# Optimization experiments

Hardware: AMD Instinct MI355X
Metric: run time of the kernel (lower is better)

Reference implementation:

```python
import math
import jax, jax.numpy as jnp
from jax import lax
import numpy as np

D_MODEL = 1024
BATCH = 32
SEQ = 256
DEPTH = 4
DEC_BATCH = 4
DEC_SEQ = 2048
PAST_LEN = 512

GRID_W = 64
NA_HEADS = 8
NA_DH = 64
NA_ROWS = 8
NA_COLS = 16
NA_QCOL_BLOCK = 16
NA_KCOL_BLOCK = 32
DIFF_HEADS = 4
DIFF_DH = 64
RET_HEADS = 8
RET_DH = 64
RET_CHUNK = 128
LRU_WIDTH = 512
LRU_BLOCKS = 8
LRU_CONV = 4
LRU_C = 8.0
N_BRANCH = 4
BRANCH_W = 512
D_FF = 4 * D_MODEL
ROPE_BASE = 10000.0
QUERY_BLOCK = 128
EPS = 1e-6
NEG_INF = -1e30

NA_W = NA_HEADS * NA_DH
DIFF_QK_W = 2 * DIFF_HEADS * DIFF_DH
DIFF_V_W = DIFF_HEADS * 2 * DIFF_DH
RET_W = RET_HEADS * RET_DH
IN_WIDTHS = (NA_W, NA_W, NA_W, DIFF_QK_W, DIFF_QK_W, DIFF_V_W, RET_W, RET_W, RET_W, RET_W, LRU_WIDTH, LRU_WIDTH, N_BRANCH * D_MODEL)
IN_WIDTH = sum(IN_WIDTHS)


def rmsnorm(x, g):
    xf = x.astype(jnp.float32)
    y = xf * lax.rsqrt(jnp.mean(jnp.square(xf), axis=-1, keepdims=True) + EPS)
    return (y * g.astype(jnp.float32)).astype(x.dtype)


def modulation(cond, ada_w, ada_b):
    m = jax.nn.silu(cond) @ ada_w + ada_b
    return [part[:, None, :] for part in jnp.split(m, 6, axis=-1)]


def split_cols(z):
    outs = []
    start = 0
    for w in IN_WIDTHS:
        outs.append(z[..., start:start + w])
        start += w
    return outs


def split_heads(z, n_heads):
    b, t, _ = z.shape
    return z.reshape(b, t, n_heads, -1).transpose(0, 2, 1, 3)


def merge_heads(z):
    b, h, t, d = z.shape
    return z.transpose(0, 2, 1, 3).reshape(b, t, h * d)


def diff_qk_heads(z):
    b, t, _ = z.shape
    return z.reshape(b, t, 2, DIFF_HEADS, DIFF_DH).transpose(0, 2, 3, 1, 4)


def axial_angles(n, dim):
    t = jnp.arange(n)
    quarter = dim // 4
    inv = ROPE_BASE ** (-jnp.arange(quarter, dtype=jnp.float32) / quarter)
    ang_r = (t // GRID_W).astype(jnp.float32)[:, None] * inv
    ang_c = (t % GRID_W).astype(jnp.float32)[:, None] * inv
    return ang_r, ang_c


def rotate(x, ang):
    x1, x2 = jnp.split(x, 2, axis=-1)
    cos = jnp.cos(ang).astype(x.dtype)
    sin = jnp.sin(ang).astype(x.dtype)
    return jnp.concatenate([x1 * cos - x2 * sin, x2 * cos + x1 * sin], axis=-1)


def axial_rope(x, ang_r, ang_c):
    xr, xc = jnp.split(x, 2, axis=-1)
    return jnp.concatenate([rotate(xr, ang_r), rotate(xc, ang_c)], axis=-1)


def dense_attention(q, k, v):
    b, h, nq, d = q.shape
    nb = nq // QUERY_BLOCK
    scale = d ** -0.5
    qb = q.reshape(b, h, nb, QUERY_BLOCK, d).transpose(2, 0, 1, 3, 4)

    def one_block(qi):
        s = jnp.einsum('bhqd,bhkd->bhqk', qi, k).astype(jnp.float32) * scale
        p = jax.nn.softmax(s, axis=-1).astype(v.dtype)
        return jnp.einsum('bhqk,bhkd->bhqd', p, v)

    o = lax.map(one_block, qb)
    return o.transpose(1, 2, 0, 3, 4).reshape(b, h, nq, d)


def diff_attention(q, k, v, lam):
    b, _, h, nq, d = q.shape
    nb = nq // QUERY_BLOCK
    scale = d ** -0.5
    qb = q.reshape(b, 2, h, nb, QUERY_BLOCK, d).transpose(3, 0, 1, 2, 4, 5)

    def one_block(qi):
        s = jnp.einsum('bchqd,bchkd->bchqk', qi, k).astype(jnp.float32) * scale
        p = jax.nn.softmax(s, axis=-1)
        a = (p[:, 0] - lam * p[:, 1]).astype(v.dtype)
        return jnp.einsum('bhqk,bhkd->bhqd', a, v)

    o = lax.map(one_block, qb)
    return o.transpose(1, 2, 0, 3, 4).reshape(b, h, nq, v.shape[-1])


def neighbourhood_attention(q, k, v, k_ctx, v_ctx, rpb):
    b, h, n, d = q.shape
    rows = n // GRID_W
    kr = min(NA_ROWS, rows)
    ncb = GRID_W // NA_QCOL_BLOCK
    nloc = kr * NA_KCOL_BLOCK
    scale = d ** -0.5
    qcol = np.arange(GRID_W).reshape(ncb, NA_QCOL_BLOCK)
    kc0 = np.clip(np.arange(ncb) * NA_QCOL_BLOCK - NA_COLS // 2, 0, GRID_W - NA_KCOL_BLOCK)
    kcol = kc0[:, None] + np.arange(NA_KCOL_BLOCK)[None, :]
    cstart = np.clip(qcol - NA_COLS // 2, 0, GRID_W - NA_COLS)
    col_ok = jnp.asarray((kcol[:, None, :] >= cstart[:, :, None]) & (kcol[:, None, :] < cstart[:, :, None] + NA_COLS))
    dc_idx = np.clip(kcol[:, None, :] - qcol[:, :, None] + NA_COLS - 1, 0, 2 * NA_COLS - 2)
    bias_cols = rpb[:, :, dc_idx]
    kg = k.reshape(b, h, rows, GRID_W, d)
    vg = v.reshape(b, h, rows, GRID_W, d)
    qg = q.reshape(b, h, rows, ncb, NA_QCOL_BLOCK, d).transpose(2, 0, 1, 3, 4, 5)

    def one_row(args):
        r, qr = args
        rs = jnp.clip(r - kr // 2, 0, rows - kr)
        k_win = lax.dynamic_slice_in_dim(kg, rs, kr, axis=2)[:, :, :, kcol].transpose(0, 1, 3, 2, 4, 5)
        v_win = lax.dynamic_slice_in_dim(vg, rs, kr, axis=2)[:, :, :, kcol].transpose(0, 1, 3, 2, 4, 5)
        dr = rs + jnp.arange(kr) - r + NA_ROWS - 1
        bias = bias_cols[:, dr].transpose(0, 2, 3, 1, 4).astype(jnp.float32)
        s_loc = jnp.einsum('bhjqd,bhjikd->bhjqik', qr, k_win).astype(jnp.float32) * scale + bias
        s_loc = jnp.where(col_ok[:, :, None, :], s_loc, NEG_INF)
        s_ctx = jnp.einsum('bhjqd,bhpd->bhjqp', qr, k_ctx).astype(jnp.float32) * scale
        s = jnp.concatenate([s_loc.reshape(b, h, ncb, NA_QCOL_BLOCK, nloc), s_ctx], axis=-1)
        p = jax.nn.softmax(s, axis=-1).astype(v.dtype)
        o_loc = jnp.einsum('bhjqn,bhjnd->bhjqd', p[..., :nloc], v_win.reshape(b, h, ncb, nloc, d))
        o_ctx = jnp.einsum('bhjqp,bhpd->bhjqd', p[..., nloc:], v_ctx)
        return o_loc + o_ctx

    o = lax.map(one_row, (jnp.arange(rows), qg))
    return o.transpose(1, 2, 0, 3, 4, 5).reshape(b, h, n, d)


def retention_chunkwise(q, k, v, log_g, s0, include_diag):
    b, h, t, _ = q.shape
    dv = v.shape[-1]
    nc = t // RET_CHUNK
    f32 = jnp.float32
    pos = jnp.arange(RET_CHUNK, dtype=f32)
    rel = pos[:, None] - pos[None, :]
    mask = rel >= 0 if include_diag else rel > 0
    lg = log_g.astype(f32)
    dmat = jnp.where(mask, jnp.exp(jnp.where(mask, rel, 0.0) * lg[:, None, None]), 0.0)
    xi = jnp.exp((pos + 1.0) * lg[:, None])[..., None]
    zeta = jnp.exp((RET_CHUNK - 1.0 - pos) * lg[:, None])[..., None]
    g_chunk = jnp.exp(RET_CHUNK * lg)[:, None, None]

    def chunks(z):
        return z.astype(f32).reshape(b, h, nc, RET_CHUNK, -1).transpose(2, 0, 1, 3, 4)

    def step(s, qkv):
        qc, kc, vc = qkv
        inner = jnp.einsum('bhnd,bhmd->bhnm', qc, kc) * dmat
        o = jnp.einsum('bhnm,bhme->bhne', inner, vc) + jnp.einsum('bhnd,bhde->bhne', qc, s) * xi
        s = g_chunk * s + jnp.einsum('bhmd,bhme->bhde', kc * zeta, vc)
        return s, o

    s_fin, o = lax.scan(step, s0.astype(f32), (chunks(q), chunks(k), chunks(v)))
    return o.transpose(1, 2, 0, 3, 4).reshape(b, h, t, dv), s_fin


def retention_bidir(q, k, v, lg_f, lg_b, s_f0, s_b0):
    o_f, s_f = retention_chunkwise(q, k, v, lg_f, s_f0, True)
    o_b, s_b = retention_chunkwise(q[:, :, ::-1], k[:, :, ::-1], v[:, :, ::-1], lg_b, s_b0, False)
    return o_f + o_b[:, :, ::-1], s_f, s_b


def centred_dwconv(x, w, bias):
    ch = x.shape[-1]
    y = lax.conv_general_dilated(x, w[:, None, :].astype(x.dtype), window_strides=(1,),
                                 padding=[((LRU_CONV - 1) // 2, LRU_CONV // 2)],
                                 dimension_numbers=('NWC', 'WIO', 'NWC'), feature_group_count=ch)
    return y + bias


def rglru_gates(x, wa, ba, wx, bx, lam):
    b, t, w = x.shape
    xf = x.astype(jnp.float32)
    xb = xf.reshape(b, t, LRU_BLOCKS, -1)
    r = jax.nn.sigmoid(jnp.einsum('btnd,nde->btne', xb, wa.astype(jnp.float32)).reshape(b, t, w) + ba.astype(jnp.float32))
    i = jax.nn.sigmoid(jnp.einsum('btnd,nde->btne', xb, wx.astype(jnp.float32)).reshape(b, t, w) + bx.astype(jnp.float32))
    log_a = -LRU_C * r * jax.nn.softplus(-lam.astype(jnp.float32))
    a = jnp.exp(log_a)
    u = jnp.sqrt(-jnp.expm1(2.0 * log_a)) * (i * xf)
    return a, u


def linear_scan(a, u, h0):
    u = u.at[:, 0].add(a[:, 0] * h0.astype(jnp.float32))

    def combine(left, right):
        a_l, u_l = left
        a_r, u_r = right
        return a_l * a_r, a_r * u_l + u_r

    _, hs = lax.associative_scan(combine, (a, u), axis=1)
    return hs


def rglru_bidir(x, p_fwd, p_bwd, h_f0, h_b0):
    a, u = rglru_gates(x, *p_fwd)
    h_f = linear_scan(a, u, h_f0)
    a, u = rglru_gates(x[:, ::-1], *p_bwd)
    h_b = linear_scan(a, u, h_b0)
    return h_f + h_b[:, ::-1], h_f[:, -1], h_b[:, -1]


def merge_branches(ys, gate_logits, w_branch, w_out):
    y = jnp.stack(ys, axis=-2)
    proj = jnp.einsum('btkw,kwd->btkd', y, w_branch)
    g = jax.nn.sigmoid(gate_logits.reshape(gate_logits.shape[:-1] + (N_BRANCH, D_MODEL)))
    return jnp.sum(g * proj, axis=-2) @ w_out


# ... rest of the reference not shown
```

## Files before the change

kernel.hip:

```cpp
#include <hip/hip_runtime.h>
#include <hip/hip_cooperative_groups.h>
#include <cstdio>
namespace cg = cooperative_groups;

#ifndef ONE_LAUNCH
#define ONE_LAUNCH 1
#endif

typedef unsigned short bf16_t;
using bf16x8 = __attribute__((ext_vector_type(8))) short;
using bf16x4 = __attribute__((ext_vector_type(4))) short;
using f32x4 = __attribute__((ext_vector_type(4))) float;
using u32x4 = __attribute__((ext_vector_type(4))) unsigned;
#define DI __device__ __forceinline__
#define MFMA16(a, b, c) __builtin_amdgcn_mfma_f32_16x16x32_bf16((a), (b), (c), 0, 0, 0)

struct P {
  const float* in[44];
  float* out;
  char* ws;
};

constexpr int D = 1024, NCTX = 8192;
constexpr int ZLD = 4160;
// ... 3 lines not shown

constexpr size_t WS_WIN = 0;
constexpr size_t WS_WBR = WS_WIN + (size_t)10240 * 1024 * 2;
constexpr size_t WS_WOUT = WS_WBR + (size_t)1024 * 2048 * 2;
constexpr size_t WS_W1 = WS_WOUT + (size_t)1024 * 1024 * 2;
constexpr size_t WS_W2 = WS_W1 + (size_t)4096 * 1024 * 2;
constexpr size_t WS_WLRU = WS_W2 + (size_t)4096 * 1024 * 2;
constexpr size_t WS_CKNA = WS_WLRU + (size_t)32 * 4096 * 2;
constexpr size_t WS_CVNA = WS_CKNA + (size_t)4 * 262144 * 2;
constexpr size_t WS_CKDF = WS_CVNA + (size_t)4 * 262144 * 2;
constexpr size_t WS_CVDF = WS_CKDF + (size_t)4 * 262144 * 2;
constexpr size_t WS_MOD = WS_CVDF + (size_t)4 * 262144 * 2;
constexpr size_t WS_H = WS_MOD + (size_t)4 * 5 * 6144 * 4;
constexpr size_t WS_Y4 = WS_H + (size_t)16384 * 1024 * 2;
constexpr size_t WS_VTNA = WS_Y4 + (size_t)16384 * 2048 * 2;
constexpr size_t WS_VTDF = WS_VTNA + (size_t)16384 * 512 * 2;
constexpr size_t WS_VTRT = WS_VTDF + (size_t)16384 * 512 * 2;
constexpr size_t WS_KTRT = WS_VTRT + (size_t)16384 * 512 * 2;
constexpr size_t WS_Z = WS_KTRT + (size_t)8192 * 512 * 2;
constexpr size_t WS_GF = WS_Z + (size_t)16384 * ZLD * 2;
constexpr size_t WS_Y = WS_Z;
constexpr size_t WS_U = WS_Z + (size_t)16384 * 1024 * 4;
constexpr size_t WS_LA = WS_GF + (size_t)16384 * 4096 * 2;
constexpr size_t WS_LU = WS_LA + (size_t)2 * 16384 * 512 * 2;
constexpr size_t WS_HF = WS_LU + (size_t)2 * 16384 * 512 * 2;
constexpr size_t WS_LG = WS_HF + (size_t)16384 * 512 * 2;
constexpr size_t WS_BAR = WS_LG + (size_t)16384 * 512 * 2;
constexpr size_t WS_END = WS_BAR + 16384;

constexpr size_t O_NAK = 16777216, O_NAV = 33554432, O_DFK = 50331648, O_DFV = 67108864, O_RF = 83886080,
                 O_RB = 88080384, O_LF = 92274688, O_LB = 92340224;
constexpr int VT_LAT = 4194304;

constexpr int SMEM_BYTES = 69632;

DI int otid() {
  int t = threadIdx.x;
  asm volatile("" : "+v"(t));
  return t;
}
typedef __bf16 hwbf2 __attribute__((ext_vector_type(2)));
typedef float f32v2 __attribute__((ext_vector_type(2)));
using u32x2 = __attribute__((ext_vector_type(2))) unsigned;
DI unsigned pk2(float a, float b) {
  f32v2 v = {a, b};
  return __builtin_bit_cast(unsigned, __builtin_convertvector(v, hwbf2));
}
DI bf16_t f2bf(float x) { return (bf16_t)(pk2(x, 0.f) & 0xffffu); }
DI float bf2f(bf16_t b) { return __uint_as_float(((unsigned)b) << 16); }
DI float bfs2f(short b) { return __uint_as_float(((unsigned)(unsigned short)b) << 16); }
DI float wave_sum(float v) {
#pragma unroll
  for (int o = 32; o > 0; o >>= 1) v += __shfl_xor(v, o);
  return v;
}
DI float sigmoidf_(float x) { return 1.f / (1.f + __expf(-x)); }
DI float gelu_tanh(float x) {
  float u = 0.7978845608028654f * (x + 0.044715f * x * x * x);
  return x * sigmoidf_(2.f * u);
}
DI bf16x8 pack8(const f32x4& a, const f32x4& b) {
  u32x4 r = {pk2(a[0], a[1]), pk2(a[2], a[3]), pk2(b[0], b[1]), pk2(b[2], b[3])};
  return __builtin_bit_cast(bf16x8, r);
}
DI bf16x4 pack4(float a, float b, float c, float d) {
  u32x2 r = {pk2(a, b), pk2(c, d)};
  return __builtin_bit_cast(bf16x4, r);
}

constexpr int GEMM_BUF_BYTES = 32768;
DI int swz_off(int rr, int c4) {
  int ob = rr * 64 + c4 * 16;
  return ob ^ (((ob >> 9) & 1) << 5);
}
template <int NI>
DI void gemm_mainloop(const bf16_t* __restrict__ A, int lda, const bf16_t* __restrict__ Bt, int ldb, int K, int row0,
                      int col0, char* smem, f32x4 (&acc)[4][NI]) {
  const int tid = otid(), lane = tid & 63, wid = tid >> 6;
  const int wm = wid >> 1, wn = wid & 1, fr = lane & 15, fq = lane >> 4;
  const int c4 = tid & 3, kh = (tid >> 3) & 1;
  const int srow = ((tid >> 4) << 1) + ((tid >> 2) & 1);
  const int gk = (kh * 4 + c4) * 8;
  const int soff = ((srow >> 4) * 2 + kh) * 1024 + swz_off(srow & 15, c4);
  const bf16_t* Ag = A + (size_t)(row0 + srow) * lda + gk;
  const bf16_t* Bg = Bt + (size_t)(col0 + srow) * ldb + gk;
  const int aoff = wm * 8192 + swz_off(fr, fq);
  const int boff = 16384 + wn * NI * 2048 + swz_off(fr, fq);
// ... 54 lines not shown
  if ((G & 63) == 0 && (ntn & 7) == 0 && (tmt & 7) == 0) {
    const int groups = G >> 6, xg = b % groups, j = b / groups;
    const int srows = tmt >> 3;
    const int s = iter * groups + xg, nsuper = srows * (ntn >> 3);
    if (s >= nsuper) return false;
    tm = (s % srows) * 8 + (j & 7);
    tn = (s / srows) * 8 + (j >> 3);
    return true;
  }
  const int id = b + iter * G;
  if (id >= tmt * ntn) return false;
  tm = id % tmt;
  tn = id / tmt;
  return true;
}

constexpr int G2_STAGE = 24576;
DI void zero_acc2(f32x4 (&acc)[8][4]) {
#pragma unroll
  for (int mi = 0; mi < 8; ++mi)
#pragma unroll
    for (int ni = 0; ni < 4; ++ni) acc[mi][ni] = f32x4{0.f, 0.f, 0.f, 0.f};
}
DI void gemm2_mainloop(const bf16_t* __restrict__ A, int lda, const bf16_t* __restrict__ Bt, int ldb, int K, int row0,
                       int col0, char* smem, f32x4 (&acc)[8][4]) {
  const int tid = otid(), lane = tid & 63, wid = tid >> 6;
  const int wm = wid >> 1, wn = wid & 1, fr = lane & 15, fq = lane >> 4;
  const int c4 = tid & 3, srow = tid >> 2;
  const int soff = (srow >> 4) * 1024 + swz_off(srow & 15, c4);
  const bf16_t* Ag = A + (size_t)(row0 + srow) * lda + c4 * 8;
  const bf16_t* Bg = Bt + (size_t)(col0 + srow) * ldb + c4 * 8;
  const int aoff = wm * 8192 + swz_off(fr, fq);
  const int boff = 16384 + wn * 4096 + swz_off(fr, fq);
  u32x4 ra[4], rb[2];
#pragma unroll
  for (int i = 0; i < 4; ++i) ra[i] = *(const u32x4*)(Ag + (size_t)(i * 64) * lda);
#pragma unroll
  for (int i = 0; i < 2; ++i) rb[i] = *(const u32x4*)(Bg + (size_t)(i * 64) * ldb);
#pragma unroll
  for (int i = 0; i < 4; ++i) *(u32x4*)(smem + soff + i * 4096) = ra[i];
#pragma unroll
  for (int i = 0; i < 2; ++i) *(u32x4*)(smem + 16384 + soff + i * 4096) = rb[i];
  __syncthreads();
  const int nk = K >> 5;
  for (int kt = 0; kt < nk; ++kt) {
    const bool more = (kt + 1) < nk;
    if (more) {
      const int k1 = (kt + 1) * 32;
#pragma unroll
      for (int i = 0; i < 4; ++i) ra[i] = *(const u32x4*)(Ag + (size_t)(i * 64) * lda + k1);
#pragma unroll
      for (int i = 0; i < 2; ++i) rb[i] = *(const u32x4*)(Bg + (size_t)(i * 64) * ldb + k1);
    }
    asm volatile("" ::: "memory");
    const char* sb = smem + (kt & 1) * G2_STAGE;
    bf16x8 bfr[4];
#pragma unroll
    for (int ni = 0; ni < 4; ++ni) bfr[ni] = *(const bf16x8*)(sb + boff + ni * 1024);
    __builtin_amdgcn_s_setprio(1);
#pragma unroll
    for (int mi = 0; mi < 8; ++mi) {
      bf16x8 af = *(const bf16x8*)(sb + aoff + mi * 1024);
#pragma unroll
      for (int ni = 0; ni < 4; ++ni) acc[mi][ni] = MFMA16(bfr[ni], af, acc[mi][ni]);
    }
    __builtin_amdgcn_s_setprio(0);
    __builtin_amdgcn_sched_barrier(0);
    if (more) {
      char* db = smem + ((kt + 1) & 1) * G2_STAGE;
#pragma unroll
      for (int i = 0; i < 4; ++i) *(u32x4*)(db + soff + i * 4096) = ra[i];
#pragma unroll
      for (int i = 0; i < 2; ++i) *(u32x4*)(db + 16384 + soff + i * 4096) = rb[i];
    }
    __syncthreads();
  }
}

constexpr int G3_STAGE = 16384;
DI void gemm3_mainloop(const bf16_t* __restrict__ A, int lda, const bf16_t* __restrict__ Bt, int ldb, int K, int row0,
                       int col0, char* smem, f32x4 (&acc)[4][4]) {
  const int tid = otid(), lane = tid & 63, wid = tid >> 6;
  const int wm = wid >> 1, wn = wid & 1, fr = lane & 15, fq = lane >> 4;
  const int c4 = tid & 3, srow = tid >> 2;
  const int soff = (srow >> 4) * 1024 + swz_off(srow & 15, c4);
  const bf16_t* Ag = A + (size_t)(row0 + srow) * lda + c4 * 8;
  const bf16_t* Bg = Bt + (size_t)(col0 + srow) * ldb + c4 * 8;
  const int aoff = wm * 4096 + swz_off(fr, fq);
  const int boff = 8192 + wn * 4096 + swz_off(fr, fq);
  u32x4 ra[2], rb[2];
#pragma unroll
  for (int i = 0; i < 2; ++i) { ra[i] = *(const u32x4*)(Ag + (size_t)(i * 64) * lda); rb[i] = *(const u32x4*)(Bg + (size_t)(i * 64) * ldb); }
#pragma unroll
  for (int i = 0; i < 2; ++i) { *(u32x4*)(smem + soff + i * 4096) = ra[i]; *(u32x4*)(smem + 8192 + soff + i * 4096) = rb[i]; }
  __syncthreads();
  const int nk = K >> 5;
  for (int kt = 0; kt < nk; ++kt) {
    const bool more = (kt + 1) < nk;
    if (more) {
      const int k1 = (kt + 1) * 32;
#pragma unroll
      for (int i = 0; i < 2; ++i) { ra[i] = *(const u32x4*)(Ag + (size_t)(i * 64) * lda + k1); rb[i] = *(const u32x4*)(Bg + (size_t)(i * 64) * ldb + k1); }
    }
    asm volatile("" ::: "memory");
    const char* sb = smem + (kt & 1) * G3_STAGE;
    bf16x8 bfr[4];
#pragma unroll
// ... 470 lines not shown
    f32x4 z = {0.f, 0.f, 0.f, 0.f};
#pragma unroll
    for (int ks = 0; ks < 2; ++ks) {
      bf16x8 a = *(const bf16x8*)(sK + (16 * s + fr) * LDT + ks * 32 + fq * 8);
      z = MFMA16(a, qf[ks], z);
    }
    S[s] = z;
  }
  __builtin_amdgcn_s_setprio(0);
}
template <int DV>
DI void pv_step(const bf16x8 (&pb)[2], const bf16_t* sV, f32x4 (&O)[DV / 16], int fr, int fq) {
  __builtin_amdgcn_s_setprio(1);
#pragma unroll
  for (int dt = 0; dt < DV / 16; ++dt) {
#pragma unroll
    for (int s2 = 0; s2 < 2; ++s2) {
      const bf16_t* base = sV + (dt * 16 + fr) * LDT + 32 * s2 + 4 * fq;
      bf16x4 lo = *(const bf16x4*)base;
      bf16x4 hi = *(const bf16x4*)(base + 16);
      bf16x8 a = __builtin_shufflevector(lo, hi, 0, 1, 2, 3, 4, 5, 6, 7);
      O[dt] = MFMA16(a, pb[s2], O[dt]);
    }
  }
  __builtin_amdgcn_s_setprio(0);
}
template <int DV>
DI void softmax_pv(f32x4 (&S)[4], const bf16_t* sV, f32x4 (&O)[DV / 16], float& m, float& lsum, int fr, int fq) {
  float tm = -1e30f;
#pragma unroll
  for (int s = 0; s < 4; ++s)
#pragma unroll
    for (int i = 0; i < 4; ++i) tm = fmaxf(tm, S[s][i]);
  tm = fmaxf(tm, __shfl_xor(tm, 16));
  tm = fmaxf(tm, __shfl_xor(tm, 32));
  const float mn = fmaxf(m, tm);
  const float alpha = __expf(m - mn);
  m = mn;
  float ps = 0.f;
#pragma unroll
  for (int s = 0; s < 4; ++s)
#pragma unroll
    for (int i = 0; i < 4; ++i) {
      float pv = __expf(S[s][i] - mn);
      S[s][i] = pv;
      ps += pv;
    }
  lsum = lsum * alpha + ps;
#pragma unroll
  for (int dt = 0; dt < DV / 16; ++dt) {
    O[dt][0] *= alpha; O[dt][1] *= alpha; O[dt][2] *= alpha; O[dt][3] *= alpha;
  }
  bf16x8 pb[2];
  pb[0] = pack8(S[0], S[1]);
  pb[1] = pack8(S[2], S[3]);
  pv_step<DV>(pb, sV, O, fr, fq);
}
template <int DV, bool SOFTMAX, class TileFn, class ScoreFn>
DI void attn_loop(int ntiles, TileFn&& tile, ScoreFn&& score, const bf16x8 (&qf)[2], f32x4 (&O)[DV / 16], float& m, float& lsum,
                  bf16_t* smem, int tid) {
  const int lane = tid & 63, fr = lane & 15, fq = lane >> 4;
  u32x4 rkA[2], rvA[DV / 32], rkB[2], rvB[DV / 32];
  const int sr = tid >> 3, sc = (tid & 7) * 8;
  auto gload = [&](int j, u32x4 (&rk)[2], u32x4 (&rv)[DV / 32]) {
    const bf16_t* Kg; const bf16_t* Vg; int ldk, ldv;
    tile(j, Kg, ldk, Vg, ldv);
#pragma unroll
    for (int i = 0; i < 2; ++i) rk[i] = *(const u32x4*)(Kg + (size_t)(sr + i * 32) * ldk + sc);
#pragma unroll
    for (int i = 0; i < DV / 32; ++i) rv[i] = *(const u32x4*)(Vg + (size_t)(sr + i * 32) * ldv + sc);
  };
  auto sstore = [&](int buf, const u32x4 (&rk)[2], const u32x4 (&rv)[DV / 32]) {
    bf16_t* sK = smem + buf * ATT_BUF;
    bf16_t* sV = sK + 64 * LDT;
#pragma unroll
    for (int i = 0; i < 2; ++i) *(u32x4*)(sK + (sr + i * 32) * LDT + sc) = rk[i];
#pragma unroll
    for (int i = 0; i < DV / 32; ++i) *(u32x4*)(sV + (sr + i * 32) * LDT + sc) = rv[i];
  };
  auto compute = [&](int buf, int j) {
    const bf16_t* sK = smem + buf * ATT_BUF;
    const bf16_t* sV = sK + 64 * LDT;
    f32x4 S[4];
    qk_scores(qf, sK, S, fr, fq);
    score(j, S);
    if (SOFTMAX) {
      softmax_pv<DV>(S, sV, O, m, lsum, fr, fq);
    } else {
      bf16x8 pb[2];
      pb[0] = pack8(S[0], S[1]);
      pb[1] = pack8(S[2], S[3]);
      pv_step<DV>(pb, sV, O, fr, fq);
    }
  };
  const int last = ntiles - 1;
  gload(0, rkA, rvA);
  gload(last < 1 ? last : 1, rkB, rvB);
  sstore(0, rkA, rvA);
  __syncthreads();
  for (int j = 0; j < ntiles; j += 2) {
    gload(j + 2 < last ? j + 2 : last, rkA, rvA);
    asm volatile("" ::: "memory");
    compute(0, j);
    __builtin_amdgcn_sched_barrier(0);
    sstore(1, rkB, rvB);
    __syncthreads();
    if (j + 1 >= ntiles) break;
    gload(j + 3 < last ? j + 3 : last, rkB, rvB);
    asm volatile("" ::: "memory");
    compute(1, j + 1);
    __builtin_amdgcn_sched_barrier(0);
    sstore(0, rkA, rvA);
    __syncthreads();
  }
}
DI void scale_scores(f32x4 (&S)[4]) {
#pragma unroll
  for (int s = 0; s < 4; ++s) { S[s][0] *= 0.125f; S[s][1] *= 0.125f; S[s][2] *= 0.125f; S[s][3] *= 0.125f; }
}

DI void dense_item(const P& p, int b, int h, int qb, char* smem) {
  const int tid = otid(), lane = tid & 63, wid = tid >> 6, fr = lane & 15, fq = lane >> 4;
  const bf16_t* Z = (const bf16_t*)(p.ws + WS_Z);
  const bf16_t* VT = (const bf16_t*)(p.ws + WS_VTNA) + (size_t)(b * 512 + h * 64) * 256;
  bf16_t* Y4 = (bf16_t*)(p.ws + WS_Y4);
  const int rowbase = b * 256;
  const int qrow = rowbase + qb * 64 + wid * 16 + fr;
  bf16x8 qf[2];
#pragma unroll
  for (int ks = 0; ks < 2; ++ks) qf[ks] = *(const bf16x8*)(Z + (size_t)qrow * ZLD + ZC_NAQ + h * 64 + ks * 32 + fq * 8);
  f32x4 O[4];
#pragma unroll
  for (int dt = 0; dt < 4; ++dt) O[dt] = f32x4{0.f, 0.f, 0.f, 0.f};
  float m = -1e30f, lsum = 0.f;
  const bf16_t* Kb = Z + (size_t)rowbase * ZLD + ZC_NAK + h * 64;
  attn_loop<64, true>(4,
      [&](int j, const bf16_t*& Kg, int& ldk, const bf16_t*& Vg, int& ldv) { Kg = Kb + (size_t)j * 64 * ZLD; ldk = ZLD; Vg = VT + j * 64; ldv = 256; },
      [&](int, f32x4 (&S)[4]) { scale_scores(S); }, qf, O, m, lsum, (bf16_t*)smem, tid);
  float lt = lsum + __shfl_xor(lsum, 16);
  lt += __shfl_xor(lt, 32);
  const float inv = 1.f / lt;
#pragma unroll
  for (int dt = 0; dt < 4; ++dt)
    *(bf16x4*)(Y4 + (size_t)qrow * 2048 + h * 64 + dt * 16 + fq * 4) = pack4(O[dt][0] * inv, O[dt][1] * inv, O[dt][2] * inv, O[dt][3] * inv);
}

DI void na_item(const P& p, int l, int b, int h, int r, char* smem) {
  float* srpb = (float*)((bf16_t*)smem + 2 * ATT_BUF);
  const int tid = otid(), lane = tid & 63, wid = tid >> 6, fr = lane & 15, fq = lane >> 4;
  const bf16_t* Z = (const bf16_t*)(p.ws + WS_Z);
  const bf16_t* VT = (const bf16_t*)(p.ws + WS_VTNA) + VT_LAT + (size_t)(b * 512 + h * 64) * 2048;
  const bf16_t* CK = (const bf16_t*)(p.ws + WS_CKNA) + (size_t)(b * 8 + h) * 32768;
  const bf16_t* CVT = (const bf16_t*)(p.ws + WS_CVNA) + (size_t)(b * 8 + h) * 32768;
  bf16_t* Y4 = (bf16_t*)(p.ws + WS_Y4);
  for (int i = tid; i < 465; i += 256) srpb[i] = p.in[19][(size_t)(l * 8 + h) * 465 + i];
  const int rowbase = NCTX + b * 2048;
  const int qcol = wid * 16 + fr;
  const int qrow = rowbase + r * 64 + qcol;
  bf16x8 qf[2];
#pragma unroll
  for (int ks = 0; ks < 2; ++ks) qf[ks] = *(const bf16x8*)(Z + (size_t)qrow * ZLD + ZC_NAQ + h * 64 + ks * 32 + fq * 8);
  f32x4 O[4];
#pragma unroll
  for (int dt = 0; dt < 4; ++dt) O[dt] = f32x4{0.f, 0.f, 0.f, 0.f};
  float m = -1e30f, lsum = 0.f;
  int rs = r - 4;
  rs = rs < 0 ? 0 : (rs > 24 ? 24 : rs);
  int cstart = qcol - 8;
  cstart = cstart < 0 ? 0 : (cstart > 48 ? 48 : cstart);
  const bf16_t* Kb = Z + (size_t)rowbase * ZLD + ZC_NAK + h * 64;
  attn_loop<64, true>(16,
      [&](int j, const bf16_t*& Kg, int& ldk, const bf16_t*& Vg, int& ldv) {
        if (j < 8) { Kg = Kb + (size_t)(rs + j) * 64 * ZLD; ldk = ZLD; Vg = VT + (rs + j) * 64; ldv = 2048; }
        else { Kg = CK + (size_t)(j - 8) * 64 * 64; ldk = 64; Vg = CVT + (j - 8) * 64; ldv = 512; }
      },
      [&](int j, f32x4 (&S)[4]) {
        if (j < 8) {
          const int dr = rs + j - r + 7;
#pragma unroll
          for (int s = 0; s < 4; ++s)
#pragma unroll
            for (int i = 0; i < 4; ++i) {
              int kcol = s * 16 + fq * 4 + i;
              bool ok = (kcol >= cstart) && (kcol < cstart + 16);
              int dc = kcol - qcol + 15;
              dc = dc < 0 ? 0 : (dc > 30 ? 30 : dc);
              float bias = srpb[dr * 31 + dc];
              S[s][i] = ok ? (S[s][i] * 0.125f + bias) : -1e30f;
            }
        } else {
          scale_scores(S);
        }
      },
      qf, O, m, lsum, (bf16_t*)smem, tid);
  float lt = lsum + __shfl_xor(lsum, 16);
  lt += __shfl_xor(lt, 32);
  const float inv = 1.f / lt;
#pragma unroll
  for (int dt = 0; dt < 4; ++dt)
    *(bf16x4*)(Y4 + (size_t)qrow * 2048 + h * 64 + dt * 16 + fq * 4) = pack4(O[dt][0] * inv, O[dt][1] * inv, O[dt][2] * inv, O[dt][3] * inv);
}

DI void diff_item(const P& p, int l, bool latent, int b, int h, int qb, char* smem) {
  const int tid = otid(), lane = tid & 63, wid = tid >> 6, fr = lane & 15, fq = lane >> 4;
  const bf16_t* Z = (const bf16_t*)(p.ws + WS_Z);
  const int T = latent ? 2048 : 256;
  const int rowbase = latent ? NCTX + b * 2048 : b * 256;
  const bf16_t* VT = (const bf16_t*)(p.ws + WS_VTDF) + (latent ? (size_t)VT_LAT + (size_t)(b * 512 + h * 128) * 2048 : (size_t)(b * 512 + h * 128) * 256);
  const bf16_t* CVT = (const bf16_t*)(p.ws + WS_CVDF) + (size_t)(b * 4 + h) * 65536;
  bf16_t* Y4 = (bf16_t*)(p.ws + WS_Y4);
  const int qrow = rowbase + qb * 64 + wid * 16 + fr;
  float d1 = p.in[20][l * 64 + lane] * p.in[21][l * 64 + lane];
  float d2 = p.in[22][l * 64 + lane] * p.in[23][l * 64 + lane];
  d1 = wave_sum(d1);
  d2 = wave_sum(d2);
  const float lam_init = 0.8f - 0.6f * expf(-0.3f * (float)l);
  const float lam = expf(d1) - expf(d2) + lam_init;
  const int nown = T >> 6;
  const int ntiles = nown + (latent ? 8 : 0);

  f32x4 O1[8];
  f32x4 O[8];
#pragma unroll 1
  for (int comp = 0; comp < 2; ++comp) {
    bf16x8 qf[2];
#pragma unroll
    for (int ks = 0; ks < 2; ++ks) qf[ks] = *(const bf16x8*)(Z + (size_t)qrow * ZLD + ZC_DFQ + comp * 256 + h * 64 + ks * 32 + fq * 8);
#pragma unroll
    for (int dt = 0; dt < 8; ++dt) O[dt] = f32x4{0.f, 0.f, 0.f, 0.f};
    float m = -1e30f, lsum = 0.f;
    const bf16_t* Kb = Z + (size_t)rowbase * ZLD + ZC_DFK + comp * 256 + h * 64;
    const bf16_t* CK = (const bf16_t*)(p.ws + WS_CKDF) + (size_t)((b * 2 + comp) * 4 + h) * 32768;
    attn_loop<128, true>(ntiles,
        [&](int j, const bf16_t*& Kg, int& ldk, const bf16_t*& Vg, int& ldv) {
          if (j < nown) { Kg = Kb + (size_t)j * 64 * ZLD; ldk = ZLD; Vg = VT + j * 64; ldv = T; }
          else { Kg = CK + (size_t)(j - nown) * 64 * 64; ldk = 64; Vg = CVT + (j - nown) * 64; ldv = 512; }
        },
        [&](int, f32x4 (&S)[4]) { scale_scores(S); }, qf, O, m, lsum, (bf16_t*)smem, tid);
    float lt = lsum + __shfl_xor(lsum, 16);
    lt += __shfl_xor(lt, 32);
    const float inv = 1.f / lt;
    if (comp == 0) {
#pragma unroll
      for (int dt = 0; dt < 8; ++dt) { O1[dt][0] = O[dt][0] * inv; O1[dt][1] = O[dt][1] * inv; O1[dt][2] = O[dt][2] * inv; O1[dt][3] = O[dt][3] * inv; }
    } else {
#pragma unroll
      for (int dt = 0; dt < 8; ++dt) {
        O[dt][0] = O1[dt][0] - lam * (O[dt][0] * inv);
        O[dt][1] = O1[dt][1] - lam * (O[dt][1] * inv);
        O[dt][2] = O1[dt][2] - lam * (O[dt][2] * inv);
        O[dt][3] = O1[dt][3] - lam * (O[dt][3] * inv);
      }
    }
  }
  float ss = 0.f;
#pragma unroll
  for (int dt = 0; dt < 8; ++dt) ss += O[dt][0] * O[dt][0] + O[dt][1] * O[dt][1] + O[dt][2] * O[dt][2] + O[dt][3] * O[dt][3];
  ss += __shfl_xor(ss, 16);
  ss += __shfl_xor(ss, 32);
  const float rsn = rsqrtf(ss * (1.f / 128.f) + 1e-6f) * (1.f - lam_init);
  const float* gn = p.in[24] + l * 128;
#pragma unroll
  for (int dt = 0; dt < 8; ++dt) {
    int dv = dt * 16 + fq * 4;
    float4 g = *(const float4*)(gn + dv);
    *(bf16x4*)(Y4 + (size_t)qrow * 2048 + 512 + h * 128 + dv) = pack4(O[dt][0] * rsn * g.x, O[dt][1] * rsn * g.y, O[dt][2] * rsn * g.z, O[dt][3] * rsn * g.w);
  }
}

DI void ret_item(const P& p, int l, bool latent, int b, int h, int qb, char* smem) {
  bf16_t* sV0 = (bf16_t*)smem + 64 * LDT;
  const int tid = otid(), lane = tid & 63, wid = tid >> 6, fr = lane & 15, fq = lane >> 4;
  const bf16_t* Z = (const bf16_t*)(p.ws + WS_Z);
  const int T = latent ? 2048 : 256;
  const int rowbase = latent ? NCTX + b * 2048 : b * 256;
  const bf16_t* VT = (const bf16_t*)(p.ws + WS_VTRT) + (latent ? (size_t)VT_LAT + (size_t)(b * 512 + h * 64) * 2048 : (size_t)(b * 512 + h * 64) * 256);
  bf16_t* Y4 = (bf16_t*)(p.ws + WS_Y4);
  const int tq = qb * 64 + wid * 16 + fr;
  const int qrow = rowbase + tq;
  const float lgf = log1pf(-expf(p.in[25][l * 8 + h]));
  const float lgb = log1pf(-expf(p.in[26][l * 8 + h]));
  bf16x8 qf[2];
#pragma unroll
  for (int ks = 0; ks < 2; ++ks) qf[ks] = *(const bf16x8*)(Z + (size_t)qrow * ZLD + ZC_RTQ + h * 64 + ks * 32 + fq * 8);
  f32x4 O[4];
#pragma unroll
  for (int dt = 0; dt < 4; ++dt) O[dt] = f32x4{0.f, 0.f, 0.f, 0.f};
  float mdummy = 0.f, ldummy = 0.f;
  const int dq = wid * 16 + fr;
  float AF[4], BF[4], AB[4], BB[4];
#pragma unroll
  for (int u = 0; u < 4; ++u) {
    AF[u] = __expf(-lgf * (float)(u * 16));
    AB[u] = __expf(lgb * (float)(u * 16));
    BF[u] = __expf(-lgf * (float)(fq * 4 + u));
    BB[u] = __expf(lgb * (float)(fq * 4 + u));
  }
  const bf16_t* Kb = Z + (size_t)rowbase * ZLD + ZC_RTK + h * 64;
  attn_loop<64, false>(T >> 6,
      [&](int j, const bf16_t*& Kg, int& ldk, const bf16_t*& Vg, int& ldv) { Kg = Kb + (size_t)j * 64 * ZLD; ldk = ZLD; Vg = VT + j * 64; ldv = T; },
      [&](int j, f32x4 (&S)[4]) {
        if (j == qb) {
#pragma unroll
          for (int s = 0; s < 4; ++s)
#pragma unroll
            for (int i = 0; i < 4; ++i) {
              int tk = j * 64 + s * 16 + fq * 4 + i;
              int dd = tq - tk;
              float w = dd >= 0 ? __expf(lgf * (float)dd) : __expf(lgb * (float)(-dd));
              S[s][i] *= w;
            }
        } else if (j < qb) {
          const float qfac = __expf(lgf * (float)((qb - j) * 64 + dq));
#pragma unroll
          for (int s = 0; s < 4; ++s) {
            const float f = qfac * AF[s];
            S[s][0] *= f * BF[0]; S[s][1] *= f * BF[1]; S[s][2] *= f * BF[2]; S[s][3] *= f * BF[3];
          }
        } else {
          const float qfac = __expf(lgb * (float)((j - qb) * 64 - dq));
#pragma unroll
          for (int s = 0; s < 4; ++s) {
            const float f = qfac * AB[s];
            S[s][0] *= f * BB[0]; S[s][1] *= f * BB[1]; S[s][2] *= f * BB[2]; S[s][3] *= f * BB[3];
          }
        }
      },
      qf, O, mdummy, ldummy, (bf16_t*)smem, tid);
  if (latent) {
    for (int dir = 0; dir < 2; ++dir) {
      const float* S0 = (dir == 0 ? p.in[6] : p.in[7]) + ((size_t)((b * 4 + l) * 8 + h)) * 4096;
#pragma unroll
      for (int i = 0; i < 4; ++i) {
        int e = (tid + i * 256) * 4;
        float4 v = *(const float4*)(S0 + e);
        int dk = e >> 6, dv = e & 63;
        sV0[(dv + 0) * LDT + dk] = f2bf(v.x);
        sV0[(dv + 1) * LDT + dk] = f2bf(v.y);
        sV0[(dv + 2) * LDT + dk] = f2bf(v.z);
        sV0[(dv + 3) * LDT + dk] = f2bf(v.w);
      }
      __syncthreads();
      const float sc = dir == 0 ? __expf(lgf * (float)(tq + 1)) : __expf(lgb * (float)(T - tq));
      bf16x8 pb[2];
#pragma unroll
      for (int s2 = 0; s2 < 2; ++s2) {
        const bf16_t* qp = Z + (size_t)qrow * ZLD + ZC_RTQ + h * 64 + 32 * s2 + 4 * fq;
        bf16x4 lo = *(const bf16x4*)qp;
        bf16x4 hi = *(const bf16x4*)(qp + 16);
        f32x4 flo = {bfs2f(lo[0]) * sc, bfs2f(lo[1]) * sc, bfs2f(lo[2]) * sc, bfs2f(lo[3]) * sc};
        f32x4 fhi = {bfs2f(hi[0]) * sc, bfs2f(hi[1]) * sc, bfs2f(hi[2]) * sc, bfs2f(hi[3]) * sc};
        pb[s2] = pack8(flo, fhi);
      }
      pv_step<64>(pb, sV0, O, fr, fq);
      __syncthreads();
    }
  }
  float ss = 0.f;
#pragma unroll
  for (int dt = 0; dt < 4; ++dt) ss += O[dt][0] * O[dt][0] + O[dt][1] * O[dt][1] + O[dt][2] * O[dt][2] + O[dt][3] * O[dt][3];
  ss += __shfl_xor(ss, 16);
  ss += __shfl_xor(ss, 32);
  const float rsn = rsqrtf(ss * (1.f / 64.f) + 1e-6f);
  const float* gn = p.in[27] + l * 512 + h * 64;
#pragma unroll
  for (int dt = 0; dt < 4; ++dt) {
    int dv = dt * 16 + fq * 4;
    float4 g = *(const float4*)(gn + dv);
    bf16x4 sg = *(const bf16x4*)(Z + (size_t)qrow * ZLD + ZC_RTG + h * 64 + dv);
    *(bf16x4*)(Y4 + (size_t)qrow * 2048 + 1024 + h * 64 + dv) =
        pack4(O[dt][0] * rsn * g.x * bfs2f(sg[0]), O[dt][1] * rsn * g.y * bfs2f(sg[1]), O[dt][2] * rsn * g.z * bfs2f(sg[2]), O[dt][3] * rsn * g.w * bfs2f(sg[3]));
  }
}

DI void ret_state_item(const P& p, int l, int b, int h) {
  const int tid_ = otid(), lane = tid_ & 63, wid = tid_ >> 6, fr = lane & 15, fq = lane >> 4;
  const bf16_t* KT = (const bf16_t*)(p.ws + WS_KTRT) + (size_t)(b * 512 + h * 64) * 256;
  const bf16_t* VT = (const bf16_t*)(p.ws + WS_VTRT) + (size_t)(b * 512 + h * 64) * 256;
  const float lgf = log1pf(-expf(p.in[25][l * 8 + h]));
  const float lgb = log1pf(-expf(p.in[26][l * 8 + h]));
  f32x4 af[4], ab[4];
#pragma unroll
  for (int nt = 0; nt < 4; ++nt) { af[nt] = f32x4{0.f, 0.f, 0.f, 0.f}; ab[nt] = f32x4{0.f, 0.f, 0.f, 0.f}; }
  for (int ks = 0; ks < 8; ++ks) {
    const int t0 = ks * 32 + fq * 8;
    bf16x8 kraw = *(const bf16x8*)(KT + (size_t)(wid * 16 + fr) * 256 + t0);
    bf16x8 kf, kb;
#pragma unroll
    for (int j = 0; j < 8; ++j) {
      float kv = bfs2f(kraw[j]);
      int t = t0 + j;
      kf[j] = (short)f2bf(kv * __expf(lgf * (float)(255 - t)));
      kb[j] = (short)f2bf(kv * __expf(lgb * (float)t));
    }
#pragma unroll
// ... 408 lines not shown
```

Measured before the change: 7.330 ms.

## Unroll GEMM and attention pipelines, use permlane reductions and exp2 softmax

The GEMM mainloop is rewritten with two register sets and alternating stages so each iteration handles two K-tiles without the old conditional logic. attn_loop gains a tiles-per-stage parameter so two K/V tiles are staged per barrier, which enlarges shared memory and moves the NA bias buffer. Cross-lane reductions switch from shuffles to permlane16/32 swaps, softmax uses exp2 with log2e folded into the score scale, and the O rescale is skipped when no row max changed. Together these aim to cut barrier, shuffle and exp overhead, at the cost of higher register and LDS pressure that may reduce occupancy.

```diff
diff --git a/kernel.hip b/kernel.hip
--- a/kernel.hip
+++ b/kernel.hip
@@ -59,7 +59,7 @@
                  O_RB = 88080384, O_LF = 92274688, O_LB = 92340224;
 constexpr int VT_LAT = 4194304;
 
-constexpr int SMEM_BYTES = 69632;
+constexpr int SMEM_BYTES = 75776;
 
 DI int otid() {
   int t = threadIdx.x;
@@ -80,6 +80,26 @@
 #pragma unroll
   for (int o = 32; o > 0; o >>= 1) v += __shfl_xor(v, o);
   return v;
+}
+DI float xmax16(float v) {
+  unsigned u = __float_as_uint(v);
+  auto r = __builtin_amdgcn_permlane16_swap(u, u, false, false);
+  return fmaxf(__uint_as_float(r[0]), __uint_as_float(r[1]));
+}
+DI float xmax32(float v) {
+  unsigned u = __float_as_uint(v);
+  auto r = __builtin_amdgcn_permlane32_swap(u, u, false, false);
+  return fmaxf(__uint_as_float(r[0]), __uint_as_float(r[1]));
+}
+DI float xsum16(float v) {
+  unsigned u = __float_as_uint(v);
+  auto r = __builtin_amdgcn_permlane16_swap(u, u, false, false);
+  return __uint_as_float(r[0]) + __uint_as_float(r[1]);
+}
+DI float xsum32(float v) {
+  unsigned u = __float_as_uint(v);
+  auto r = __builtin_amdgcn_permlane32_swap(u, u, false, false);
+  return __uint_as_float(r[0]) + __uint_as_float(r[1]);
 }
 DI float sigmoidf_(float x) { return 1.f / (1.f + __expf(-x)); }
 DI float gelu_tanh(float x) {
@@ -200,28 +220,24 @@
   const bf16_t* Bg = Bt + (size_t)(col0 + srow) * ldb + c4 * 8;
   const int aoff = wm * 8192 + swz_off(fr, fq);
   const int boff = 16384 + wn * 4096 + swz_off(fr, fq);
-  u32x4 ra[4], rb[2];
-#pragma unroll
-  for (int i = 0; i < 4; ++i) ra[i] = *(const u32x4*)(Ag + (size_t)(i * 64) * lda);
-#pragma unroll
-  for (int i = 0; i < 2; ++i) rb[i] = *(const u32x4*)(Bg + (size_t)(i * 64) * ldb);
-#pragma unroll
-  for (int i = 0; i < 4; ++i) *(u32x4*)(smem + soff + i * 4096) = ra[i];
-#pragma unroll
-  for (int i = 0; i < 2; ++i) *(u32x4*)(smem + 16384 + soff + i * 4096) = rb[i];
-  __syncthreads();
+  u32x4 raA[4], rbA[2], raB[4], rbB[2];
   const int nk = K >> 5;
-  for (int kt = 0; kt < nk; ++kt) {
-    const bool more = (kt + 1) < nk;
-    if (more) {
-      const int k1 = (kt + 1) * 32;
-#pragma unroll
-      for (int i = 0; i < 4; ++i) ra[i] = *(const u32x4*)(Ag + (size_t)(i * 64) * lda + k1);
-#pragma unroll
-      for (int i = 0; i < 2; ++i) rb[i] = *(const u32x4*)(Bg + (size_t)(i * 64) * ldb + k1);
-    }
-    asm volatile("" ::: "memory");
-    const char* sb = smem + (kt & 1) * G2_STAGE;
+  auto gload = [&](int kt, u32x4 (&ra)[4], u32x4 (&rb)[2]) __attribute__((always_inline)) {
+    const int k1 = kt * 32;
+#pragma unroll
+    for (int i = 0; i < 4; ++i) ra[i] = *(const u32x4*)(Ag + (size_t)(i * 64) * lda + k1);
+#pragma unroll
+    for (int i = 0; i < 2; ++i) rb[i] = *(const u32x4*)(Bg + (size_t)(i * 64) * ldb + k1);
+  };
+  auto sstore = [&](int st, const u32x4 (&ra)[4], const u32x4 (&rb)[2]) __attribute__((always_inline)) {
+    char* db = smem + st * G2_STAGE;
+#pragma unroll
+    for (int i = 0; i < 4; ++i) *(u32x4*)(db + soff + i * 4096) = ra[i];
+#pragma unroll
+    for (int i = 0; i < 2; ++i) *(u32x4*)(db + 16384 + soff + i * 4096) = rb[i];
+  };
+  auto compute = [&](int st) __attribute__((always_inline)) {
+    const char* sb = smem + st * G2_STAGE;
     bf16x8 bfr[4];
 #pragma unroll
     for (int ni = 0; ni < 4; ++ni) bfr[ni] = *(const bf16x8*)(sb + boff + ni * 1024);
@@ -233,14 +249,23 @@
       for (int ni = 0; ni < 4; ++ni) acc[mi][ni] = MFMA16(bfr[ni], af, acc[mi][ni]);
     }
     __builtin_amdgcn_s_setprio(0);
+  };
+  gload(0, raA, rbA);
+  gload(1, raB, rbB);
+  sstore(0, raA, rbA);
+  __syncthreads();
+  for (int kt = 0; kt < nk; kt += 2) {
+    gload(kt + 2 < nk ? kt + 2 : nk - 1, raA, rbA);
+    asm volatile("" ::: "memory");
+    compute(0);
     __builtin_amdgcn_sched_barrier(0);
-    if (more) {
-      char* db = smem + ((kt + 1) & 1) * G2_STAGE;
-#pragma unroll
-      for (int i = 0; i < 4; ++i) *(u32x4*)(db + soff + i * 4096) = ra[i];
-#pragma unroll
-      for (int i = 0; i < 2; ++i) *(u32x4*)(db + 16384 + soff + i * 4096) = rb[i];
-    }
+    sstore(1, raB, rbB);
+    __syncthreads();
+    gload(kt + 3 < nk ? kt + 3 : nk - 1, raB, rbB);
+    asm volatile("" ::: "memory");
+    compute(1);
+    __builtin_amdgcn_sched_barrier(0);
+    sstore(0, raA, rbA);
     __syncthreads();
   }
 }
@@ -777,80 +802,106 @@
   for (int s = 0; s < 4; ++s)
 #pragma unroll
     for (int i = 0; i < 4; ++i) tm = fmaxf(tm, S[s][i]);
-  tm = fmaxf(tm, __shfl_xor(tm, 16));
-  tm = fmaxf(tm, __shfl_xor(tm, 32));
+  tm = xmax32(xmax16(tm));
   const float mn = fmaxf(m, tm);
-  const float alpha = __expf(m - mn);
+  const float alpha = __builtin_amdgcn_exp2f(m - mn);
+  const bool grew = mn != m;
   m = mn;
   float ps = 0.f;
 #pragma unroll
   for (int s = 0; s < 4; ++s)
 #pragma unroll
     for (int i = 0; i < 4; ++i) {
-      float pv = __expf(S[s][i] - mn);
+      float pv = __builtin_amdgcn_exp2f(S[s][i] - mn);
       S[s][i] = pv;
       ps += pv;
     }
   lsum = lsum * alpha + ps;
-#pragma unroll
-  for (int dt = 0; dt < DV / 16; ++dt) {
-    O[dt][0] *= alpha; O[dt][1] *= alpha; O[dt][2] *= alpha; O[dt][3] *= alpha;
+  if (__any(grew)) {
+#pragma unroll
+    for (int dt = 0; dt < DV / 16; ++dt) {
+      O[dt][0] *= alpha; O[dt][1] *= alpha; O[dt][2] *= alpha; O[dt][3] *= alpha;
+    }
   }
   bf16x8 pb[2];
   pb[0] = pack8(S[0], S[1]);
   pb[1] = pack8(S[2], S[3]);
   pv_step<DV>(pb, sV, O, fr, fq);
 }
-template <int DV, bool SOFTMAX, class TileFn, class ScoreFn>
+template <int DV, bool SOFTMAX, int TPS, class TileFn, class ScoreFn>
 DI void attn_loop(int ntiles, TileFn&& tile, ScoreFn&& score, const bf16x8 (&qf)[2], f32x4 (&O)[DV / 16], float& m, float& lsum,
                   bf16_t* smem, int tid) {
   const int lane = tid & 63, fr = lane & 15, fq = lane >> 4;
-  u32x4 rkA[2], rvA[DV / 32], rkB[2], rvB[DV / 32];
+  constexpr int TILE_EL = (64 + DV) * LDT, STAGE_EL = TPS * TILE_EL;
+  u32x4 rkA[TPS][2], rvA[TPS][DV / 32], rkB[TPS][2], rvB[TPS][DV / 32];
   const int sr = tid >> 3, sc = (tid & 7) * 8;
-  auto gload = [&](int j, u32x4 (&rk)[2], u32x4 (&rv)[DV / 32]) {
-    const bf16_t* Kg; const bf16_t* Vg; int ldk, ldv;
-    tile(j, Kg, ldk, Vg, ldv);
-#pragma unroll
-    for (int i = 0; i < 2; ++i) rk[i] = *(const u32x4*)(Kg + (size_t)(sr + i * 32) * ldk + sc);
-#pragma unroll
-    for (int i = 0; i < DV / 32; ++i) rv[i] = *(const u32x4*)(Vg + (size_t)(sr + i * 32) * ldv + sc);
+  auto gload = [&](int step, u32x4 (&rk)[TPS][2], u32x4 (&rv)[TPS][DV / 32]) __attribute__((always_inline)) {
+#pragma unroll
+    for (int u = 0; u < TPS; ++u) {
+      const bf16_t* Kg; const bf16_t* Vg; int ldk, ldv;
+      tile(step * TPS + u, Kg, ldk, Vg, ldv);
+#pragma unroll
+      for (int i = 0; i < 2; ++i) rk[u][i] = *(const u32x4*)(Kg + (size_t)(sr + i * 32) * ldk + sc);
+#pragma unroll
+      for (int i = 0; i < DV / 32; ++i) rv[u][i] = *(const u32x4*)(Vg + (size_t)(sr + i * 32) * ldv + sc);
+    }
   };
-  auto sstore = [&](int buf, const u32x4 (&rk)[2], const u32x4 (&rv)[DV / 32]) {
-    bf16_t* sK = smem + buf * ATT_BUF;
-    bf16_t* sV = sK + 64 * LDT;
-#pragma unroll
-    for (int i = 0; i < 2; ++i) *(u32x4*)(sK + (sr + i * 32) * LDT + sc) = rk[i];
-#pragma unroll
-    for (int i = 0; i < DV / 32; ++i) *(u32x4*)(sV + (sr + i * 32) * LDT + sc) = rv[i];
+  auto sstore = [&](int buf, const u32x4 (&rk)[TPS][2], const u32x4 (&rv)[TPS][DV / 32]) __attribute__((always_inline)) {
+#pragma unroll
+    for (int u = 0; u < TPS; ++u) {
+      bf16_t* sK = smem + buf * STAGE_EL + u * TILE_EL;
+      bf16_t* sV = sK + 64 * LDT;
+#pragma unroll
+      for (int i = 0; i < 2; ++i) *(u32x4*)(sK + (sr + i * 32) * LDT + sc) = rk[u][i];
+#pragma unroll
+      for (int i = 0; i < DV / 32; ++i) *(u32x4*)(sV + (sr + i * 32) * LDT + sc) = rv[u][i];
+    }
   };
-  auto compute = [&](int buf, int j) {
-    const bf16_t* sK = smem + buf * ATT_BUF;
-    const bf16_t* sV = sK + 64 * LDT;
-    f32x4 S[4];
-    qk_scores(qf, sK, S, fr, fq);
-    score(j, S);
-    if (SOFTMAX) {
-      softmax_pv<DV>(S, sV, O, m, lsum, fr, fq);
-    } else {
-      bf16x8 pb[2];
-      pb[0] = pack8(S[0], S[1]);
-      pb[1] = pack8(S[2], S[3]);
-      pv_step<DV>(pb, sV, O, fr, fq);
+  auto compute = [&](int buf, int step) __attribute__((always_inline)) {
+#pragma unroll
+    for (int u = 0; u < TPS; ++u) {
+      const bf16_t* sK = smem + buf * STAGE_EL + u * TILE_EL;
+      const bf16_t* sV = sK + 64 * LDT;
+      f32x4 S[4];
+      qk_scores(qf, sK, S, fr, fq);
+      score(step * TPS + u, S);
+      if (SOFTMAX) {
+        softmax_pv<DV>(S, sV, O, m, lsum, fr, fq);
+      } else {
+        bf16x8 pb[2];
+        pb[0] = pack8(S[0], S[1]);
+        pb[1] = pack8(S[2], S[3]);
+        pv_step<DV>(pb, sV, O, fr, fq);
+      }
     }
   };
-  const int last = ntiles - 1;
+  const int nsteps = ntiles / TPS, last = nsteps - 1;
+  if (TPS > 1) {
+    gload(0, rkA, rvA);
+    sstore(0, rkA, rvA);
+    __syncthreads();
+    for (int j = 0; j < nsteps; ++j) {
+      gload(j + 1 < last ? j + 1 : last, rkA, rvA);
+      asm volatile("" ::: "memory");
+      compute(j & 1, j);
+      __builtin_amdgcn_sched_barrier(0);
+      sstore((j + 1) & 1, rkA, rvA);
+      __syncthreads();
+    }
+    return;
+  }
   gload(0, rkA, rvA);
   gload(last < 1 ? last : 1, rkB, rvB);
   sstore(0, rkA, rvA);
   __syncthreads();
-  for (int j = 0; j < ntiles; j += 2) {
+  for (int j = 0; j < nsteps; j += 2) {
     gload(j + 2 < last ? j + 2 : last, rkA, rvA);
     asm volatile("" ::: "memory");
     compute(0, j);
     __builtin_amdgcn_sched_barrier(0);
     sstore(1, rkB, rvB);
     __syncthreads();
-    if (j + 1 >= ntiles) break;
+    if (j + 1 >= nsteps) break;
     gload(j + 3 < last ? j + 3 : last, rkB, rvB);
     asm volatile("" ::: "memory");
     compute(1, j + 1);
@@ -861,7 +912,7 @@
 }
 DI void scale_scores(f32x4 (&S)[4]) {
 #pragma unroll
-  for (int s = 0; s < 4; ++s) { S[s][0] *= 0.125f; S[s][1] *= 0.125f; S[s][2] *= 0.125f; S[s][3] *= 0.125f; }
+  for (int s = 0; s < 4; ++s) { S[s][0] *= 0.18033688f; S[s][1] *= 0.18033688f; S[s][2] *= 0.18033688f; S[s][3] *= 0.18033688f; }
 }
 
 DI void dense_item(const P& p, int b, int h, int qb, char* smem) {
@@ -879,11 +930,10 @@
   for (int dt = 0; dt < 4; ++dt) O[dt] = f32x4{0.f, 0.f, 0.f, 0.f};
   float m = -1e30f, lsum = 0.f;
   const bf16_t* Kb = Z + (size_t)rowbase * ZLD + ZC_NAK + h * 64;
-  attn_loop<64, true>(4,
-      [&](int j, const bf16_t*& Kg, int& ldk, const bf16_t*& Vg, int& ldv) { Kg = Kb + (size_t)j * 64 * ZLD; ldk = ZLD; Vg = VT + j * 64; ldv = 256; },
-      [&](int, f32x4 (&S)[4]) { scale_scores(S); }, qf, O, m, lsum, (bf16_t*)smem, tid);
-  float lt = lsum + __shfl_xor(lsum, 16);
-  lt += __shfl_xor(lt, 32);
+  attn_loop<64, true, 2>(4,
+      [&](int j, const bf16_t*& Kg, int& ldk, const bf16_t*& Vg, int& ldv) __attribute__((always_inline)) { Kg = Kb + (size_t)j * 64 * ZLD; ldk = ZLD; Vg = VT + j * 64; ldv = 256; },
+      [&](int, f32x4 (&S)[4]) __attribute__((always_inline)) { scale_scores(S); }, qf, O, m, lsum, (bf16_t*)smem, tid);
+  const float lt = xsum32(xsum16(lsum));
   const float inv = 1.f / lt;
 #pragma unroll
   for (int dt = 0; dt < 4; ++dt)
@@ -891,7 +941,7 @@
 }
 
 DI void na_item(const P& p, int l, int b, int h, int r, char* smem) {
-  float* srpb = (float*)((bf16_t*)smem + 2 * ATT_BUF);
+  float* srpb = (float*)(smem + 73728);
   const int tid = otid(), lane = tid & 63, wid = tid >> 6, fr = lane & 15, fq = lane >> 4;
   const bf16_t* Z = (const bf16_t*)(p.ws + WS_Z);
   const bf16_t* VT = (const bf16_t*)(p.ws + WS_VTNA) + VT_LAT + (size_t)(b * 512 + h * 64) * 2048;
@@ -914,12 +964,12 @@
   int cstart = qcol - 8;
   cstart = cstart < 0 ? 0 : (cstart > 48 ? 48 : cstart);
   const bf16_t* Kb = Z + (size_t)rowbase * ZLD + ZC_NAK + h * 64;
-  attn_loop<64, true>(16,
-      [&](int j, const bf16_t*& Kg, int& ldk, const bf16_t*& Vg, int& ldv) {
+  attn_loop<64, true, 2>(16,
+      [&](int j, const bf16_t*& Kg, int& ldk, const bf16_t*& Vg, int& ldv) __attribute__((always_inline)) {
         if (j < 8) { Kg = Kb + (size_t)(rs + j) * 64 * ZLD; ldk = ZLD; Vg = VT + (rs + j) * 64; ldv = 2048; }
         else { Kg = CK + (size_t)(j - 8) * 64 * 64; ldk = 64; Vg = CVT + (j - 8) * 64; ldv = 512; }
       },
-      [&](int j, f32x4 (&S)[4]) {
+      [&](int j, f32x4 (&S)[4]) __attribute__((always_inline)) {
         if (j < 8) {
           const int dr = rs + j - r + 7;
 #pragma unroll
@@ -931,15 +981,14 @@
               int dc = kcol - qcol + 15;
               dc = dc < 0 ? 0 : (dc > 30 ? 30 : dc);
               float bias = srpb[dr * 31 + dc];
-              S[s][i] = ok ? (S[s][i] * 0.125f + bias) : -1e30f;
+              S[s][i] = ok ? (S[s][i] * 0.18033688f + bias * 1.44269504f) : -1e30f;
             }
         } else {
           scale_scores(S);
         }
       },
       qf, O, m, lsum, (bf16_t*)smem, tid);
-  float lt = lsum + __shfl_xor(lsum, 16);
-  lt += __shfl_xor(lt, 32);
+  const float lt = xsum32(xsum16(lsum));
   const float inv = 1.f / lt;
 #pragma unroll
   for (int dt = 0; dt < 4; ++dt)
@@ -976,14 +1025,13 @@
     float m = -1e30f, lsum = 0.f;
     const bf16_t* Kb = Z + (size_t)rowbase * ZLD + ZC_DFK + comp * 256 + h * 64;
     const bf16_t* CK = (const bf16_t*)(p.ws + WS_CKDF) + (size_t)((b * 2 + comp) * 4 + h) * 32768;
-    attn_loop<128, true>(ntiles,
-        [&](int j, const bf16_t*& Kg, int& ldk, const bf16_t*& Vg, int& ldv) {
+    attn_loop<128, true, 1>(ntiles,
+        [&](int j, const bf16_t*& Kg, int& ldk, const bf16_t*& Vg, int& ldv) __attribute__((always_inline)) {
           if (j < nown) { Kg = Kb + (size_t)j * 64 * ZLD; ldk = ZLD; Vg = VT + j * 64; ldv = T; }
           else { Kg = CK + (size_t)(j - nown) * 64 * 64; ldk = 64; Vg = CVT + (j - nown) * 64; ldv = 512; }
         },
-        [&](int, f32x4 (&S)[4]) { scale_scores(S); }, qf, O, m, lsum, (bf16_t*)smem, tid);
-    float lt = lsum + __shfl_xor(lsum, 16);
-    lt += __shfl_xor(lt, 32);
+        [&](int, f32x4 (&S)[4]) __attribute__((always_inline)) { scale_scores(S); }, qf, O, m, lsum, (bf16_t*)smem, tid);
+    const float lt = xsum32(xsum16(lsum));
     const float inv = 1.f / lt;
     if (comp == 0) {
 #pragma unroll
@@ -1001,8 +1049,7 @@
   float ss = 0.f;
 #pragma unroll
   for (int dt = 0; dt < 8; ++dt) ss += O[dt][0] * O[dt][0] + O[dt][1] * O[dt][1] + O[dt][2] * O[dt][2] + O[dt][3] * O[dt][3];
-  ss += __shfl_xor(ss, 16);
-  ss += __shfl_xor(ss, 32);
+  ss = xsum32(xsum16(ss));
   const float rsn = rsqrtf(ss * (1.f / 128.f) + 1e-6f) * (1.f - lam_init);
   const float* gn = p.in[24] + l * 128;
 #pragma unroll
@@ -1042,9 +1089,9 @@
     BB[u] = __expf(lgb * (float)(fq * 4 + u));
   }
   const bf16_t* Kb = Z + (size_t)rowbase * ZLD + ZC_RTK + h * 64;
-  attn_loop<64, false>(T >> 6,
-      [&](int j, const bf16_t*& Kg, int& ldk, const bf16_t*& Vg, int& ldv) { Kg = Kb + (size_t)j * 64 * ZLD; ldk = ZLD; Vg = VT + j * 64; ldv = T; },
-      [&](int j, f32x4 (&S)[4]) {
+  attn_loop<64, false, 2>(T >> 6,
+      [&](int j, const bf16_t*& Kg, int& ldk, const bf16_t*& Vg, int& ldv) __attribute__((always_inline)) { Kg = Kb + (size_t)j * 64 * ZLD; ldk = ZLD; Vg = VT + j * 64; ldv = T; },
+      [&](int j, f32x4 (&S)[4]) __attribute__((always_inline)) {
         if (j == qb) {
 #pragma unroll
           for (int s = 0; s < 4; ++s)
@@ -1104,8 +1151,7 @@
   float ss = 0.f;
 #pragma unroll
   for (int dt = 0; dt < 4; ++dt) ss += O[dt][0] * O[dt][0] + O[dt][1] * O[dt][1] + O[dt][2] * O[dt][2] + O[dt][3] * O[dt][3];
-  ss += __shfl_xor(ss, 16);
-  ss += __shfl_xor(ss, 32);
+  ss = xsum32(xsum16(ss));
   const float rsn = rsqrtf(ss * (1.f / 64.f) + 1e-6f);
   const float* gn = p.in[27] + l * 512 + h * 64;
 #pragma unroll
```

Measured after the change: 7.269 ms. About the same (-0.8%).
